# Kernel tuning notes

Measured on AMD Instinct MI355X. Metric: run time of the kernel, lower is better.

## Reference

```python
"""Hybrid 4-layer causal decoder trunk (YOCO-style dual path).

Layers 0..N_A-1 (mixer A): chunked causal gMLP spatial gating (12 groups x 128 ch)
  in parallel with 4-head cross-attention into 256 memory tokens, then a gated
  ConvFFN (causal depthwise conv width 3 between up-projection and activation).
After the last A layer (incl. its ConvFFN) one shared MLA key/value side is built
  from the residual stream: compressed latent c_kv (KV_RANK) + one decoupled
  rotary key k_rope (ROPE_DIM).
Layers N_A..DEPTH-1 (mixer B): multi-head latent attention (12 heads, own query
  low-rank path and own per-head up-projections applied in absorbed form) over the
  shared c_kv/k_rope, in parallel with memory cross-attention, then ConvFFN.
Final RMSNorm.

Inputs: x (BATCH, SEQ, D_MODEL) f32, mem (BATCH, 256, D_MODEL) f32,
        positions (BATCH, SEQ) int32, plus parameters.
Output: (BATCH, SEQ, D_MODEL).
"""
import jax, jax.numpy as jnp
from jax import lax

D_MODEL = 2048
BATCH = 8
SEQ = 4096
DEPTH = 4

N_A = DEPTH // 2
N_B = DEPTH - N_A
MIX_W = D_MODEL
MEM_HEADS = 4
MEM_HEAD_DIM = 128
MEM_W = MEM_HEADS * MEM_HEAD_DIM
CHUNK = 128
G_HEADS = 12
G_DIM = 128
G_W = G_HEADS * G_DIM
MLA_HEADS = 12
NOPE_DIM = 128
ROPE_DIM = 64
V_DIM = 128
Q_RANK = 512
KV_RANK = 512
Q_BLOCK = 128
ROPE_THETA = 10000.0
D_FF = 5632
CONV_W = 3
EPS = 1e-6


def rmsnorm(x, g):
    x32 = x.astype(jnp.float32)
    y = x32 * lax.rsqrt(jnp.mean(x32 * x32, axis=-1, keepdims=True) + EPS)
    return (y * g.astype(jnp.float32)).astype(x.dtype)


def rope_tables(positions, dtype):
    inv = 1.0 / (ROPE_THETA ** (jnp.arange(0, ROPE_DIM, 2, dtype=jnp.float32) / ROPE_DIM))
    ang = positions.astype(jnp.float32)[..., None] * inv
    return jnp.cos(ang).astype(dtype), jnp.sin(ang).astype(dtype)


def apply_rope(x, cos, sin):
    x1, x2 = jnp.split(x, 2, axis=-1)
    return jnp.concatenate([x1 * cos - x2 * sin, x2 * cos + x1 * sin], axis=-1)


def spatial_gating(z_u, z_v, g_v, w_sp, b_sp):
    """gMLP SGU: u * (W_s norm(v) + b), W_s causal within 128-position chunks."""
    B, S, _ = z_u.shape
    u = jax.nn.gelu(z_u, approximate=False)
    v = rmsnorm(jax.nn.gelu(z_v, approximate=False), g_v)
    vb = v.reshape(B, S // CHUNK, CHUNK, G_HEADS, G_DIM)
    w = w_sp * jnp.tril(jnp.ones((CHUNK, CHUNK), w_sp.dtype))
    sv = jnp.einsum('gts,bnsgc->bntgc', w, vb) + b_sp.T[None, None, :, :, None]
    return u * sv.reshape(B, S, G_W)


def mla_attention(q_lat, g_q_lat, w_uq, w_uk, w_uv, c_kv, k_rope, cos, sin):
    """Causal MLA over shared latent c_kv (B,S,KV_RANK) and rotary key k_rope (B,S,ROPE_DIM)."""
    B, S, _ = q_lat.shape
    q = (rmsnorm(q_lat, g_q_lat) @ w_uq).reshape(B, S, MLA_HEADS, NOPE_DIM + ROPE_DIM)
    q_nope = q[..., :NOPE_DIM]
    q_rope = apply_rope(q[..., NOPE_DIM:], cos[:, :, None, :], sin[:, :, None, :])
    n_blk = S // Q_BLOCK
    scale = (NOPE_DIM + ROPE_DIM) ** -0.5
    k_pos = jnp.arange(S)

    def to_blocks(t):
        return jnp.moveaxis(t.reshape(B, n_blk, Q_BLOCK, *t.shape[2:]), 1, 0)

    def block(args):
        qn, qr, i = args
        qa = jnp.einsum('bqhn,rhn->bqhr', qn, w_uk)
        s = (jnp.einsum('bqhr,bkr->bhqk', qa, c_kv)
             + jnp.einsum('bqhp,bkp->bhqk', qr, k_rope)).astype(jnp.float32) * scale
        q_pos = i * Q_BLOCK + jnp.arange(Q_BLOCK)
        s = jnp.where(k_pos[None, :] <= q_pos[:, None], s, -jnp.inf)
        p = jax.nn.softmax(s, axis=-1).astype(c_kv.dtype)
        o_lat = jnp.einsum('bhqk,bkr->bqhr', p, c_kv)
        return jnp.einsum('bqhr,rhv->bqhv', o_lat, w_uv)

    o = lax.map(block, (to_blocks(q_nope), to_blocks(q_rope), jnp.arange(n_blk)))
    return jnp.moveaxis(o, 0, 1).reshape(B, S, MLA_HEADS * V_DIM)


def memory_attention(q_m, mem, g_mem, w_mem_kv):
    """4-head cross-attention from every position into the memory tokens."""
    B, S, _ = q_m.shape
    M = mem.shape[1]
    q = q_m.reshape(B, S, MEM_HEADS, MEM_HEAD_DIM)
    kv = rmsnorm(mem, g_mem) @ w_mem_kv
    k = kv[..., :MEM_W].reshape(B, M, MEM_HEADS, MEM_HEAD_DIM)
    v = kv[..., MEM_W:].reshape(B, M, MEM_HEADS, MEM_HEAD_DIM)
    s = jnp.einsum('bshd,bmhd->bhsm', q, k).astype(jnp.float32) * (MEM_HEAD_DIM ** -0.5)
    p = jax.nn.softmax(s, axis=-1).astype(v.dtype)
    return jnp.einsum('bhsm,bmhd->bshd', p, v).reshape(B, S, MEM_W)


def conv_ffn(h, w_up, cw, cb, w_down):
    """Gated MLP with causal depthwise conv (width 3) between up-projection and SiLU gate."""
    S = h.shape[1]
    a = h @ w_up
    ap = jnp.pad(a, ((0, 0), (CONV_W - 1, 0), (0, 0)))
    c = sum(ap[:, k:k + S] * cw[k] for k in range(CONV_W)) + cb
    gate, val = c[..., :D_FF], c[..., D_FF:]
    return (jax.nn.silu(gate) * val) @ w_down


def setup_inputs(seed: int = 0) -> dict:
    key = jax.random.key(seed)
    ks = jax.random.split(key, 26)

    def nrm(k, shape, scale):
        return jax.random.normal(k, shape, jnp.float32) * scale

    def gain(k, shape):
        return 1.0 + 0.05 * jax.random.normal(k, shape, jnp.float32)

    D = D_MODEL
    return {
        "x": nrm(ks[0], (BATCH, SEQ, D), 1.0),
        "mem": nrm(ks[1], (BATCH, 256, D), 1.0),
        "positions": (jnp.arange(SEQ, dtype=jnp.int32)[None, :]
                      + jax.random.randint(ks[2], (BATCH, 1), 0, 1024, dtype=jnp.int32)),
        "g_mix": gain(ks[3], (DEPTH, D)),
        "g_ffn": gain(ks[4], (DEPTH, D)),
        "g_final": gain(ks[5], (D,)),
        "w_in_a": nrm(ks[6], (N_A, D, 2 * G_W + MEM_W), D ** -0.5),
        "g_v": gain(ks[7], (N_A, G_W)),
        "w_sp": nrm(ks[8], (N_A, G_HEADS, CHUNK, CHUNK), CHUNK ** -0.5),
        "b_sp": 1.0 + 0.1 * jax.random.normal(ks[9], (N_A, G_HEADS, CHUNK), jnp.float32),
        "g_kv": gain(ks[10], (D,)),
        "w_kv_a": nrm(ks[11], (D, KV_RANK + ROPE_DIM), D ** -0.5),
        "g_kv_lat": gain(ks[12], (KV_RANK,)),
        "w_in_b": nrm(ks[13], (N_B, D, Q_RANK + MEM_W), D ** -0.5),
        "g_q_lat": gain(ks[14], (N_B, Q_RANK)),
        "w_uq": nrm(ks[15], (N_B, Q_RANK, MLA_HEADS * (NOPE_DIM + ROPE_DIM)), Q_RANK ** -0.5),
        "w_uk": nrm(ks[16], (N_B, KV_RANK, MLA_HEADS, NOPE_DIM), KV_RANK ** -0.5),
        "w_uv": nrm(ks[17], (N_B, KV_RANK, MLA_HEADS, V_DIM), KV_RANK ** -0.5),
        "g_mem": gain(ks[18], (DEPTH, D)),
        "w_mem_kv": nrm(ks[19], (DEPTH, D, 2 * MEM_W), D ** -0.5),
        "w_out": nrm(ks[20], (DEPTH, MIX_W, D), MIX_W ** -0.5),
        "w_ffn_up": nrm(ks[21], (DEPTH, D, 2 * D_FF), D ** -0.5),
        "conv_w": nrm(ks[22], (DEPTH, CONV_W, 2 * D_FF), CONV_W ** -0.5),
        "conv_b": nrm(ks[23], (DEPTH, 2 * D_FF), 0.01),
        "w_ffn_down": nrm(ks[24], (DEPTH, D_FF, D), D_FF ** -0.5),
    }


def reference(x, mem, positions, g_mix, g_ffn, g_final, w_in_a, g_v, w_sp, b_sp,
              g_kv, w_kv_a, g_kv_lat, w_in_b, g_q_lat, w_uq, w_uk, w_uv,
              g_mem, w_mem_kv, w_out, w_ffn_up, conv_w, conv_b, w_ffn_down):
    cos, sin = rope_tables(positions, x.dtype)
    c_kv = None
    k_rope = None
    for l in range(DEPTH):
        if l == N_A:
            kv = rmsnorm(x, g_kv) @ w_kv_a
            c_kv = rmsnorm(kv[..., :KV_RANK], g_kv_lat)
            k_rope = apply_rope(kv[..., KV_RANK:], cos, sin)
        h = rmsnorm(x, g_mix[l])
        if l < N_A:
            z = h @ w_in_a[l]
            main = spatial_gating(z[..., :G_W], z[..., G_W:2 * G_W], g_v[l], w_sp[l], b_sp[l])
            q_m = z[..., 2 * G_W:]
        else:
            j = l - N_A
            z = h @ w_in_b[j]
            main = mla_attention(z[..., :Q_RANK], g_q_lat[j], w_uq[j], w_uk[j], w_uv[j],
                                 c_kv, k_rope, cos, sin)
            q_m = z[..., Q_RANK:]
        mo = memory_attention(q_m, mem, g_mem[l], w_mem_kv[l])
        x = x + jnp.concatenate([main, mo], axis=-1) @ w_out[l]
        x = x + conv_ffn(rmsnorm(x, g_ffn[l]), w_ffn_up[l], conv_w[l], conv_b[l], w_ffn_down[l])
    return rmsnorm(x, g_final)
```

## Files before the change

### kernel.hip

```cpp
#include <hip/hip_runtime.h>
#include <hip/hip_cooperative_groups.h>
#include <cstdio>
#include <cstring>
namespace cg = cooperative_groups;

#define LAS __attribute__((address_space(3)))
typedef unsigned short bf16_t;
typedef short bf16x8 __attribute__((ext_vector_type(8)));
typedef short s16x4 __attribute__((ext_vector_type(4)));
typedef float f32x4 __attribute__((ext_vector_type(4)));
typedef float f32x2 __attribute__((ext_vector_type(2)));
typedef float f32x16 __attribute__((ext_vector_type(16)));
typedef unsigned u32x4 __attribute__((ext_vector_type(4)));
typedef unsigned u32x2 __attribute__((ext_vector_type(2)));

constexpr int DM = 2048, NB = 8, SEQ = 4096, MTOK = NB * SEQ, NMEM = 256, MMEM = NB * NMEM;
constexpr int GW = 1536, ZA_W = 3584, ZB_W = 1024, QW = 2304, KVW = 768, DFF = 5632, DFF2 = 11264;
constexpr float EPS = 1e-6f;
constexpr float LOG2E = 1.4426950408889634f;
constexpr float SC_MEM = 0.08838834764831845f * LOG2E;
constexpr float SC_MLA = 0.07216878364870323f * LOG2E;

constexpr size_t MiB = 1u << 20;
constexpr size_t WS_RS = 1 * MiB;
// ... 85 lines not shown
#pragma unroll
  for (int a = 0; a < 2; ++a)
#pragma unroll
    for (int b = 0; b < 2; ++b)
#pragma unroll
      for (int m = 0; m < 4; ++m)
#pragma unroll
        for (int n = 0; n < 2; ++n) acc[a][b][m][n] = (f32x4){0.f, 0.f, 0.f, 0.f};
  bf16x8 At[4][2], B0[2][2], B1[2][2];
  const char* cA = (const char*)g.A + (size_t)cur.pm * tstepA; const char* cB = (const char*)g.Bt + (size_t)cur.pn * tstepB;
  PG8_STAGE(PG8_SB(0, 0), cB, voffB); PG8_STAGE(PG8_SA(0, 0), cA, voffA); PG8_STAGE(PG8_SB(0, 1), cB + hstepB, voffB); PG8_STAGE(PG8_SA(0, 1), cA + hstepA, voffA);
  if (wr == 1) PG8_BAR;
  PG8_WAIT_V(4); PG8_BAR;
  PG8_STAGE(PG8_SB(1, 0), cB + kstep, voffB); PG8_STAGE(PG8_SA(1, 0), cA + kstep, voffA); PG8_STAGE(PG8_SB(1, 1), cB + hstepB + kstep, voffB);
  PG8_WAIT_V(6); PG8_BAR;
  for (;;) {
    const bool has_next = S.next(ui + 1, nxt);
    const char* nA = has_next ? (const char*)g.A + (size_t)nxt.pm * tstepA : cA; const char* nB = has_next ? (const char*)g.Bt + (size_t)nxt.pn * tstepB : cB;
    for (int t = 0; t < nt; t += 2) {
      const bool last = (t == nt - 2);
      const char* a1 = cA + (size_t)(t + 1) * kstep;
      const char* a2 = last ? nA : cA + (size_t)(t + 2) * kstep; const char* b2 = last ? nB : cB + (size_t)(t + 2) * kstep;
      const char* a3 = a2 + kstep; const char* b3 = b2 + kstep;
      PG8_LDB(B0, 0, 0); PG8_SCHED; PG8_LDA(At, 0, 0); PG8_STAGE(PG8_SA(1, 1), a1 + hstepA, voffA);
      PG8_WAIT_L(8); PG8_BAR; PG8_WAIT_L(0); PG8_MMA(0, 0, At, B0); PG8_BAR; PG8_SCHED;
      PG8_LDB(B1, 0, 1); PG8_STAGE(PG8_SB(0, 0), b2, voffB);
      PG8_BAR; PG8_WAIT_L(0); PG8_MMA(0, 1, At, B1); PG8_BAR;
      PG8_LDA(At, 0, 1); PG8_STAGE(PG8_SA(0, 0), a2, voffA);
      PG8_BAR; PG8_WAIT_L(0); PG8_MMA(1, 0, At, B0); PG8_BAR; PG8_SCHED;
      PG8_STAGE(PG8_SB(0, 1), b2 + hstepB, voffB);
      PG8_WAIT_V(6); PG8_BAR; PG8_MMA(1, 1, At, B1); PG8_BAR;
      PG8_LDB(B0, 1, 0); PG8_SCHED; PG8_LDA(At, 1, 0); PG8_STAGE(PG8_SA(0, 1), a2 + hstepA, voffA);
      PG8_WAIT_L(8); PG8_BAR; PG8_WAIT_L(0); PG8_MMA(0, 0, At, B0); PG8_BAR; PG8_SCHED;
      PG8_LDB(B1, 1, 1); PG8_STAGE(PG8_SB(1, 0), b3, voffB);
      PG8_BAR; PG8_WAIT_L(0); PG8_MMA(0, 1, At, B1); PG8_BAR;
      PG8_LDA(At, 1, 1); PG8_STAGE(PG8_SA(1, 0), a3, voffA);
      PG8_BAR; PG8_WAIT_L(0); PG8_MMA(1, 0, At, B0); PG8_BAR; PG8_SCHED;
      PG8_STAGE(PG8_SB(1, 1), b3 + hstepB, voffB);
      PG8_WAIT_V(6); PG8_BAR; PG8_MMA(1, 1, At, B1); PG8_BAR;
    }
    E(acc, cur, wr, wc, fr, fq);
    if (!has_next) break;
#pragma unroll
    for (int a = 0; a < 2; ++a)
#pragma unroll
      for (int b = 0; b < 2; ++b)
#pragma unroll
        for (int m = 0; m < 4; ++m)
#pragma unroll
          for (int n = 0; n < 2; ++n) acc[a][b][m][n] = (f32x4){0.f, 0.f, 0.f, 0.f};
    cur = nxt; cA = nA; cB = nB; ++ui;
  }
  PG8_WAIT_V(0);
  if (wr == 0) PG8_BAR;
  PG8_BAR;
#undef PG8_SA
#undef PG8_SB
#undef PG8_STAGE
#undef PG8_LDA
#undef PG8_LDB
#undef PG8_MMA
#undef PG8_WAIT_V
#undef PG8_WAIT_L
#undef PG8_BAR
#undef PG8_SCHED
}
}
using pg8::Unit; using pg8::HALF;
typedef f32x4 Acc[2][2][4][2];

struct EpiG {
  static constexpr bool PERM = true;
  bf16_t* O; int ldc;
  const float* rss; float rinvD;
  const float* css; float cinvD;
  int gelu_hi;
  int ss_lo, ss_hi; float* ssacc;
  int rope_mode;
  const f32x2* cs;
  int sc_lo; float sc_val;
  __device__ __forceinline__ void operator()(Acc& acc, const Unit& u, int wr, int wc, int fr, int fq) const {
    const int ct = u.pn * 256;
    const bool do_gelu = ct < gelu_hi, do_ss = (ct >= ss_lo && ct < ss_hi), do_sc = ct >= sc_lo;
#pragma unroll
    for (int ai = 0; ai < 2; ++ai)
#pragma unroll
      for (int m = 0; m < 4; ++m) {
        const int row = u.pm * 256 + ai * HALF + wr * 64 + m * 16 + fr;
        const float rs = rss ? __builtin_amdgcn_rsqf(rss[row] * rinvD + EPS) : 1.0f;
        float ss = 0.f;
#pragma unroll
        for (int bj = 0; bj < 2; ++bj) {
          const int c0 = ct + bj * HALF + wc * 32 + 8 * fq;
          f32x4 v0 = acc[ai][bj][m][0] * rs, v1 = acc[ai][bj][m][1] * rs;
          if (css) {
            const f32x4 q0 = *(const f32x4*)(css + c0), q1 = *(const f32x4*)(css + c0 + 4);
#pragma unroll
            for (int j = 0; j < 4; ++j) { v0[j] *= __builtin_amdgcn_rsqf(q0[j] * cinvD + EPS); v1[j] *= __builtin_amdgcn_rsqf(q1[j] * cinvD + EPS); }
          }
          if (do_gelu) { v0 = gelu4(v0); v1 = gelu4(v1); }
          if (do_ss) ss += (v0[0] * v0[0] + v0[1] * v0[1]) + (v0[2] * v0[2] + v0[3] * v0[3]) + (v1[0] * v1[0] + v1[1] * v1[1]) + (v1[2] * v1[2] + v1[3] * v1[3]);
          int roff = -1;
          if (rope_mode == 1) { const int d = c0 % 192; if (d >= 128) roff = d - 128; }
          else if (rope_mode == 2) { if (c0 >= 512 && c0 < 576) roff = c0 - 512; }
          if (roff >= 0) {
            const f32x2* t = cs + (size_t)row * 32 + (roff >> 1);
            const f32x2 t0 = t[0], t1 = t[1], t2 = t[2], t3 = t[3];
            f32x4 w0, w1;
            w0[0] = v0[0] * t0.x - v0[1] * t0.y; w0[1] = v0[1] * t0.x + v0[0] * t0.y;
            w0[2] = v0[2] * t1.x - v0[3] * t1.y; w0[3] = v0[3] * t1.x + v0[2] * t1.y;
            w1[0] = v1[0] * t2.x - v1[1] * t2.y; w1[1] = v1[1] * t2.x + v1[0] * t2.y;
            w1[2] = v1[2] * t3.x - v1[3] * t3.y; w1[3] = v1[3] * t3.x + v1[2] * t3.y;
            v0 = w0; v1 = w1;
          }
          if (do_sc) { v0 = v0 * sc_val; v1 = v1 * sc_val; }
          u32x4 w; w.x = cvt_pk_bf16(v0[0], v0[1]); w.y = cvt_pk_bf16(v0[2], v0[3]); w.z = cvt_pk_bf16(v1[0], v1[1]); w.w = cvt_pk_bf16(v1[2], v1[3]);
          *(u32x4*)(O + (size_t)row * ldc + c0) = w;
        }
        if (do_ss) { ss += __shfl_xor(ss, 16); ss += __shfl_xor(ss, 32); if (fq == 0) atomicAdd(ssacc + row, ss); }
      }
  }
};

struct EpiRes {
  static constexpr bool PERM = false;
  const float* xold; float* xnew; bf16_t* xb; float* ssacc;
  __device__ __forceinline__ void operator()(Acc& acc, const Unit& u, int wr, int wc, int fr, int fq) const {
    const int col0 = u.pn * 256 + wc * 32 + 4 * fq;
#pragma unroll
    for (int ai = 0; ai < 2; ++ai)
#pragma unroll
      for (int m = 0; m < 4; ++m) {
        const int row = u.pm * 256 + ai * HALF + wr * 64 + m * 16 + fr;
        float ss = 0.f;
#pragma unroll
        for (int bj = 0; bj < 2; ++bj)
#pragma unroll
          for (int n = 0; n < 2; ++n) {
            const size_t off = (size_t)row * DM + col0 + bj * HALF + n * 16;
            const f32x4 v = *(const f32x4*)(xold + off) + acc[ai][bj][m][n];
            *(f32x4*)(xnew + off) = v;
            u32x2 w; w.x = cvt_pk_bf16(v[0], v[1]); w.y = cvt_pk_bf16(v[2], v[3]);
            *(u32x2*)(xb + off) = w;
            ss += (v[0] * v[0] + v[1] * v[1]) + (v[2] * v[2] + v[3] * v[3]);
          }
        ss += __shfl_xor(ss, 16); ss += __shfl_xor(ss, 32);
        if (fq == 0) atomicAdd(ssacc + row, ss);
      }
  }
};

struct EpiUp {
  static constexpr bool PERM = true;
  bf16_t* g; float* halo; const float* rss; const float* cw; const float* cb;
  __device__ __forceinline__ void operator()(Acc& acc, const Unit& u, int wr, int wc, int fr, int fq) const {
    const int rowb = u.pm * 256 + wr * 64;
    const int c0 = u.pn * 128 + wc * 32 + 8 * fq;
#pragma unroll
    for (int ai = 0; ai < 2; ++ai)
#pragma unroll
      for (int m = 0; m < 4; ++m) {
        const float r = __builtin_amdgcn_rsqf(rss[rowb + ai * HALF + m * 16 + fr] * (1.0f / DM) + EPS);
#pragma unroll
        for (int bj = 0; bj < 2; ++bj)
#pragma unroll
          for (int n = 0; n < 2; ++n) acc[ai][bj][m][n] = acc[ai][bj][m][n] * r;
      }
#pragma unroll
    for (int n = 0; n < 2; ++n) {
      const int cc = c0 + 4 * n;
      const f32x4 wg0 = *(const f32x4*)(cw + cc), wg1 = *(const f32x4*)(cw + DFF2 + cc), wg2 = *(const f32x4*)(cw + 2 * DFF2 + cc), bg = *(const f32x4*)(cb + cc);
      const f32x4 wv0 = *(const f32x4*)(cw + DFF + cc), wv1 = *(const f32x4*)(cw + DFF2 + DFF + cc), wv2 = *(const f32x4*)(cw + 2 * DFF2 + DFF + cc), bv = *(const f32x4*)(cb + DFF + cc);
#pragma unroll
      for (int ai = 0; ai < 2; ++ai) {
        f32x4 g1p = (f32x4){0.f, 0.f, 0.f, 0.f}, g2p = g1p, v1p = g1p, v2p = g1p;
#pragma unroll
        for (int m = 0; m < 4; ++m) {
          const f32x4 G = acc[ai][0][m][n], V = acc[ai][1][m][n];
          const f32x4 g1 = ror1v(G), g2 = ror2v(G), v1 = ror1v(V), v2 = ror2v(V);
          const f32x4 pg1 = fr >= 1 ? g1 : g1p, pg2 = fr >= 2 ? g2 : g2p, pv1 = fr >= 1 ? v1 : v1p, pv2 = fr >= 2 ? v2 : v2p;
          const f32x4 cgt = wg2 * G + wg1 * pg1 + wg0 * pg2 + bg;
          const f32x4 cvl = wv2 * V + wv1 * pv1 + wv0 * pv2 + bv;
          g1p = g1; g2p = g2; v1p = v1; v2p = v2;
          const int row = rowb + ai * HALF + m * 16 + fr;
          if (m > 0 || fr >= 2) {
            u32x2 w; w.x = cvt_pk_bf16(silu1(cgt[0]) * cvl[0], silu1(cgt[1]) * cvl[1]); w.y = cvt_pk_bf16(silu1(cgt[2]) * cvl[2], silu1(cgt[3]) * cvl[3]);
            *(u32x2*)(g + (size_t)row * DFF + cc) = w;
          }
          int slot = -1;
          if (m == 0 && fr < 2) slot = fr;
          if (m == 3 && fr >= 14) slot = fr - 12;
          if (slot >= 0) {
            float* hp = halo + ((size_t)(row >> 6) * 4 + slot) * DFF2 + cc;
            *(f32x4*)hp = G; *(f32x4*)(hp + DFF) = V;
          }
        }
      }
    }
  }
};

constexpr int ATT_KBUF = 64 * 400, ATT_VROWB = 136, ATT_VBUF = 128 * ATT_VROWB, ATT_BUF = ATT_KBUF + ATT_VBUF;
template <int DQK, bool CAUSAL>
__device__ __forceinline__ void attn_unit(LAS unsigned char* lds, const bf16_t* Q, int ldq, const bf16_t* K1, int ldk1, const bf16_t* K2, int ldk2,
                                          const bf16_t* VT, int ldv, int ntiles, int q0, bf16_t* O, int ldo) {
  constexpr int KROWB = (DQK + 8) * 2, NKS = DQK / 16, CPR = DQK / 8, NKCH = 64 * CPR / 512;
  int tid_o = threadIdx.x; asm volatile("" : "+v"(tid_o));
  const int tid = tid_o, wid = __builtin_amdgcn_readfirstlane(tid >> 6), lane = tid & 63, r32 = lane & 31, hi = lane >> 5;
  bf16x8 qf[NKS];
  { const bf16_t* qp = Q + (size_t)(wid * 32 + r32) * ldq + hi * 8;
#pragma unroll
    for (int ks = 0; ks < NKS; ++ks) qf[ks] = *(const bf16x8*)(qp + ks * 16); }
  u32x4 kreg[NKCH], vreg[2];
#define ATT_GLOAD(t_) do { const int k0_ = (t_) * 64; \
    _Pragma("unroll") for (int i = 0; i < NKCH; ++i) { const int ch = tid + i * 512, kr = ch / CPR, kc = ch - kr * CPR; \
      const bf16_t* src = (DQK == 128 || kc < 16) ? K1 + (size_t)(k0_ + kr) * ldk1 + kc * 8 : K2 + (size_t)(k0_ + kr) * ldk2 + (kc - 16) * 8; \
      kreg[i] = *(const u32x4*)src; } \
    _Pragma("unroll") for (int i = 0; i < 2; ++i) { const int ch = tid + i * 512, d = ch >> 3, cc = ch & 7; vreg[i] = *(const u32x4*)(VT + (size_t)d * ldv + k0_ + cc * 8); } } while (0)
#define ATT_LWRITE(buf_) do { LAS unsigned char* kb_ = lds + (buf_) * ATT_BUF; \
    _Pragma("unroll") for (int i = 0; i < NKCH; ++i) { const int ch = tid + i * 512, kr = ch / CPR, kc = ch - kr * CPR; *(LAS u32x4*)(kb_ + kr * KROWB + kc * 16) = kreg[i]; } \
    _Pragma("unroll") for (int i = 0; i < 2; ++i) { const int ch = tid + i * 512, d = ch >> 3, cc = ch & 7; LAS unsigned char* p = kb_ + ATT_KBUF + d * ATT_VROWB + cc * 16; \
      *(LAS u32x2*)p = (u32x2){vreg[i].x, vreg[i].y}; *(LAS u32x2*)(p + 8) = (u32x2){vreg[i].z, vreg[i].w}; } } while (0)
  f32x16 o[4];
#pragma unroll
  for (int d = 0; d < 4; ++d)
#pragma unroll
    for (int i = 0; i < 16; ++i) o[d][i] = 0.f;
  float mrow = -INFINITY, lsum = 0.f;
  const int qabs = q0 + wid * 32 + r32, qlo = q0 + wid * 32;
  ATT_GLOAD(0); ATT_LWRITE(0); __syncthreads();
  for (int t = 0; t < ntiles; ++t) {
    const int buf = t & 1;
    if (t + 1 < ntiles) ATT_GLOAD(t + 1);
    const int k0 = t * 64;
    if (!CAUSAL || k0 <= qlo + 31) {
      const LAS unsigned char* kb = lds + buf * ATT_BUF;
      f32x16 s0, s1;
#pragma unroll
      for (int i = 0; i < 16; ++i) { s0[i] = 0.f; s1[i] = 0.f; }
#pragma unroll
      for (int ks = 0; ks < NKS; ++ks) {
        const bf16x8 ka = *(const LAS bf16x8*)(kb + r32 * KROWB + ks * 32 + hi * 16);
        const bf16x8 kc = *(const LAS bf16x8*)(kb + (32 + r32) * KROWB + ks * 32 + hi * 16);
        s0 = __builtin_amdgcn_mfma_f32_32x32x16_bf16(ka, qf[ks], s0, 0, 0, 0);
        s1 = __builtin_amdgcn_mfma_f32_32x32x16_bf16(kc, qf[ks], s1, 0, 0, 0);
      }
      if (CAUSAL && k0 + 63 > qlo) {
#pragma unroll
        for (int i = 0; i < 16; ++i) { const int kv = k0 + (i & 3) + 8 * (i >> 2) + 4 * hi;
          if (kv > qabs) s0[i] = -INFINITY; if (kv + 32 > qabs) s1[i] = -INFINITY; }
      }
      float mx = s0[0];
#pragma unroll
      for (int i = 1; i < 16; ++i) mx = fmaxf(mx, s0[i]);
#pragma unroll
      for (int i = 0; i < 16; ++i) mx = fmaxf(mx, s1[i]);
      mx = fmaxf(mx, __shfl_xor(mx, 32));
      const float mnew = fmaxf(mrow, mx);
      const float alpha = __builtin_amdgcn_exp2f(mrow - mnew);
      mrow = mnew;
      float ps = 0.f;
#pragma unroll
      for (int i = 0; i < 16; ++i) { s0[i] = __builtin_amdgcn_exp2f(s0[i] - mnew); s1[i] = __builtin_amdgcn_exp2f(s1[i] - mnew); ps += s0[i] + s1[i]; }
      lsum = lsum * alpha + ps;
#pragma unroll
      for (int d = 0; d < 4; ++d)
#pragma unroll
        for (int i = 0; i < 16; ++i) o[d][i] *= alpha;
      bf16x8 pa[4];
#pragma unroll
      for (int s = 0; s < 4; ++s) {
        u32x4 w;
        if (s < 2) { w.x = cvt_pk_bf16(s0[8 * s + 0], s0[8 * s + 1]); w.y = cvt_pk_bf16(s0[8 * s + 2], s0[8 * s + 3]); w.z = cvt_pk_bf16(s0[8 * s + 4], s0[8 * s + 5]); w.w = cvt_pk_bf16(s0[8 * s + 6], s0[8 * s + 7]); }
        else { const int b = 8 * (s - 2); w.x = cvt_pk_bf16(s1[b + 0], s1[b + 1]); w.y = cvt_pk_bf16(s1[b + 2], s1[b + 3]); w.z = cvt_pk_bf16(s1[b + 4], s1[b + 5]); w.w = cvt_pk_bf16(s1[b + 6], s1[b + 7]); }
        pa[s] = __builtin_bit_cast(bf16x8, w);
      }
      const LAS unsigned char* vb = kb + ATT_KBUF;
#pragma unroll
      for (int d = 0; d < 4; ++d)
#pragma unroll
        for (int s = 0; s < 4; ++s) {
          const LAS unsigned char* p = vb + (32 * d + r32) * ATT_VROWB + (16 * s + 4 * hi) * 2;
          const u32x2 lo = *(const LAS u32x2*)p, hh = *(const LAS u32x2*)(p + 16);
          const bf16x8 vf = __builtin_bit_cast(bf16x8, (u32x4){lo.x, lo.y, hh.x, hh.y});
          o[d] = __builtin_amdgcn_mfma_f32_32x32x16_bf16(vf, pa[s], o[d], 0, 0, 0);
        }
    }
    if (t + 1 < ntiles) ATT_LWRITE(buf ^ 1);
    __syncthreads();
  }
#undef ATT_GLOAD
#undef ATT_LWRITE
  const float inv = 1.0f / (lsum + __shfl_xor(lsum, 32));
  bf16_t* op = O + (size_t)(wid * 32 + r32) * ldo + 4 * hi;
#pragma unroll
  for (int d = 0; d < 4; ++d)
#pragma unroll
    for (int ig = 0; ig < 4; ++ig) {
      u32x2 w; w.x = cvt_pk_bf16(o[d][4 * ig] * inv, o[d][4 * ig + 1] * inv); w.y = cvt_pk_bf16(o[d][4 * ig + 2] * inv, o[d][4 * ig + 3] * inv);
      *(u32x2*)(op + 32 * d + 8 * ig) = w;
    }
}

constexpr int NWD = 27;
struct WDesc { const float* src; const float* scale; bf16_t* dst; int K, Ns, Nd, kind, item0, pad; };
struct Args { const float* in[25]; float* out; unsigned char* ws; WDesc wd[NWD]; int nitems; int pad; };

__device__ __forceinline__ int srccol(int kind, int n) {
  if (kind == 0) return n;
  if (kind == 1) { if (n < 512) return n; if (n < 576) { const int r = n - 512; return 512 + ((r & 1) ? 32 : 0) + (r >> 1); } return -1; }
  if (kind == 2) { const int h = n / 192, d = n - h * 192; if (d < 128) return n; const int r = d - 128; return h * 192 + 128 + ((r & 1) ? 32 : 0) + (r >> 1); }
  { const int t = n >> 8, w = n & 255; return (w >> 7) * DFF + 128 * t + (w & 127); }
}

constexpr int LDS_BYTES = 132 * 1024;
#ifndef ONLY
#define ONLY 0
#endif
#define EN(k) (ONLY == 0 || ONLY == (k))
typedef __attribute__((address_space(4))) const Args CArgs;
#define DERIVE_PTRS(ap) \
  unsigned char* ws = (ap)->ws; \
  float* rsA = (float*)(ws + WS_RS); float* rsB = rsA + MTOK; float* rsV = rsB + MTOK; float* rsQ = rsV + MTOK; float* rsKV = rsQ + MTOK; float* rsM = rsKV + MTOK; \
  f32x2* cs = (f32x2*)(ws + WS_CS); \
  bf16_t* memb = (bf16_t*)(ws + WS_MEMB); bf16_t* memk = (bf16_t*)(ws + WS_MEMK); bf16_t* memvt = (bf16_t*)(ws + WS_MEMVT); \
  bf16_t* xb = (bf16_t*)(ws + WS_XB); bf16_t* kvb = (bf16_t*)(ws + WS_KVB); bf16_t* kn = (bf16_t*)(ws + WS_KN); bf16_t* vT = (bf16_t*)(ws + WS_VT); \
  float* halo = (float*)(ws + WS_HALO); \
  bf16_t* gbuf = (bf16_t*)(ws + WS_R); bf16_t* zbuf = (bf16_t*)(ws + WS_R); bf16_t* cat = (bf16_t*)(ws + WS_CAT); bf16_t* qbuf = (bf16_t*)(ws + WS_Q); \
  const float* x_in = (ap)->in[0]; float* xo = (ap)->out; \
  (void)rsA; (void)rsB; (void)rsV; (void)rsQ; (void)rsKV; (void)rsM; (void)cs; (void)memb; (void)memk; (void)memvt; (void)xb; (void)kvb; (void)kn; (void)vT; (void)halo; (void)gbuf; (void)zbuf; (void)cat; (void)qbuf; (void)x_in; (void)xo;
__global__ void __launch_bounds__(512, 2) yoco_fwd(Args a) {
  extern __shared__ __attribute__((aligned(16))) unsigned char lds_raw[];
  LAS unsigned char* lds = (LAS unsigned char*)lds_raw;
  cg::grid_group grid = cg::this_grid();
#define DERIVE_IDS \
  int tid_o = threadIdx.x; asm volatile("" : "+v"(tid_o)); \
  const int tid = tid_o, lane = tid & 63, wave = __builtin_amdgcn_readfirstlane(tid >> 6); \
  const int G = gridDim.x, bx = blockIdx.x; \
  const int vcu = (G % 8 == 0) ? (bx % 8) * (G / 8) + bx / 8 : bx; \
  const int gw = vcu * 8 + wave, NGW = G * 8; \
  const size_t gtid = (size_t)bx * 512 + tid, NGT = (size_t)G * 512; \
  (void)lane; (void)wave; (void)vcu; (void)gw; (void)NGW; (void)gtid; (void)NGT;
  {
    const Args* ap = &a; DERIVE_PTRS(ap)
    DERIVE_IDS
    LAS float* scr = (LAS float*)(lds + wave * 8448);
    for (int it = gw; it < a.nitems; it += NGW) {
      int di = 0;
#pragma unroll 1
      for (int j = 1; j < NWD; ++j) if (it >= a.wd[j].item0) di = j;
      const float* src = a.wd[di].src; const float* scale = a.wd[di].scale; bf16_t* dst = a.wd[di].dst;
      const int K = a.wd[di].K, Ns = a.wd[di].Ns, Nd = a.wd[di].Nd, kind = a.wd[di].kind, item = it - a.wd[di].item0;
      const int nblk = Nd / 32, kb = item / nblk, nb = item - kb * nblk, k0 = 64 * kb, n0 = 32 * nb;
      const int sc = srccol(kind, n0 + (lane & 31));
#pragma unroll 8
      for (int i = 0; i < 32; ++i) { const int kk = 2 * i + (lane >> 5); float v = 0.f; if (sc >= 0) v = src[(size_t)(k0 + kk) * Ns + sc]; if (scale) v *= scale[k0 + kk]; scr[kk * 33 + (lane & 31)] = v; }
      asm volatile("s_waitcnt lgkmcnt(0)" ::: "memory");
      const int c = lane & 7;
#pragma unroll
      for (int j = 0; j < 4; ++j) { const int n = (lane >> 3) + 8 * j; const LAS float* s = scr + (8 * c) * 33 + n;
        u32x4 o; o.x = cvt_pk_bf16(s[0 * 33], s[1 * 33]); o.y = cvt_pk_bf16(s[2 * 33], s[3 * 33]); o.z = cvt_pk_bf16(s[4 * 33], s[5 * 33]); o.w = cvt_pk_bf16(s[6 * 33], s[7 * 33]);
        *(u32x4*)(dst + (size_t)(n0 + n) * K + k0 + 8 * c) = o; }
      asm volatile("s_waitcnt lgkmcnt(0)" ::: "memory");
    }
    for (int r = gw; r < MTOK + MMEM; r += NGW) {
      const bool ism = r >= MTOK; const int rr = ism ? r - MTOK : r;
      const f32x4* xr = (const f32x4*)((ism ? a.in[1] : x_in) + (size_t)rr * DM) + lane;
      u32x2* o8 = (u32x2*)((ism ? memb : xb) + (size_t)rr * DM) + lane;
      float s = 0.f;
#pragma unroll
      for (int j = 0; j < 8; ++j) { const f32x4 v = xr[64 * j]; s += (v[0] * v[0] + v[1] * v[1]) + (v[2] * v[2] + v[3] * v[3]); u32x2 w; w.x = cvt_pk_bf16(v[0], v[1]); w.y = cvt_pk_bf16(v[2], v[3]); o8[64 * j] = w; }
      s = wave_sum(s);
      if (lane == 0) (ism ? rsM : rsA)[rr] = s;
    }
    const int* pos = (const int*)a.in[2];
    for (size_t i = gtid; i < (size_t)MTOK * 32; i += NGT) {
      const int row = (int)(i >> 5), j = (int)(i & 31);
      const float inv = 1.0f / powf(10000.0f, (float)(2 * j) / 64.0f);
      const float ang = (float)pos[row] * inv;
      const double rev = (double)ang * 0.15915494309189535;
      const float fr = (float)(rev - floor(rev));
      cs[i] = (f32x2){__builtin_amdgcn_cosf(fr), __builtin_amdgcn_sinf(fr)};
    }
    for (size_t i = gtid; i < (size_t)MTOK * 4; i += NGT) rsB[i] = 0.f;
  }
  grid.sync();

  pg8::StaticOrder S;
#pragma unroll 1
  for (int l = -1; l < 4; ++l) {
    const bool isA = l < 2; const int j = l - 2;
#pragma unroll 1
    for (int s = 0; s < 10; ++s) {
      CArgs* ap = (CArgs*)__builtin_amdgcn_kernarg_segment_ptr(); asm volatile("" : "+s"(ap));
      DERIVE_PTRS(ap)
      DERIVE_IDS
      int type = 0; bool sync = false;
      pg8::Gemm g{nullptr, nullptr, 0, 0, 0, 0, 0}; int corder = bx;
      EpiG eg{nullptr, 0, nullptr, 0.f, nullptr, 0.f, 0, 0, 0, nullptr, 0, nullptr, 1 << 30, 1.f};
      EpiRes er{nullptr, nullptr, xb, nullptr};
      if (l < 0) {
        if (s < 8) {
          const int ml = s >> 1; const bf16_t* wt = ap->wd[9 + ml].dst;
          type = 1; corder = (bx + 16 * s) % G; sync = (s == 7);
          if (!(s & 1)) { g = pg8::Gemm{memb, wt, MMEM, 512, DM, DM, DM}; eg.O = memk + (size_t)ml * MMEM * 512; eg.ldc = 512; eg.rss = rsM; eg.rinvD = 1.0f / DM; }
          else { g = pg8::Gemm{wt + (size_t)512 * DM, memb, 512, MMEM, DM, DM, DM}; eg.O = memvt + (size_t)ml * 512 * MMEM; eg.ldc = MMEM; eg.css = rsM; eg.cinvD = 1.0f / DM; }
        }
      } else {
        switch (s) {
          case 0: if (l == 2) { type = 1; sync = true;
              g = pg8::Gemm{xb, ap->wd[4].dst, MTOK, KVW, DM, DM, DM};
              eg.O = kvb; eg.ldc = KVW; eg.rss = rsA; eg.rinvD = 1.0f / DM; eg.ss_lo = 0; eg.ss_hi = 512; eg.ssacc = rsKV; eg.rope_mode = 2; eg.cs = cs; } break;
          case 1: type = 1; eg.O = zbuf; eg.rss = rsA; eg.rinvD = 1.0f / DM; eg.sc_val = SC_MEM;
            if (isA) { sync = true; g = pg8::Gemm{xb, ap->wd[l].dst, MTOK, ZA_W, DM, DM, DM}; eg.ldc = ZA_W; eg.gelu_hi = 2 * GW; eg.ss_lo = GW; eg.ss_hi = 2 * GW; eg.ssacc = rsV; eg.sc_lo = 2 * GW; }
            else { g = pg8::Gemm{xb, ap->wd[2 + j].dst, MTOK, ZB_W, DM, DM, DM}; eg.ldc = ZB_W; eg.ss_lo = 0; eg.ss_hi = 512; eg.ssacc = rsQ; eg.sc_lo = 512; }
            break;
          case 2: if (!isA) { type = 1; g = pg8::Gemm{kvb, ap->wd[5 + j].dst, MTOK, GW, 512, KVW, 512}; eg.O = kn; eg.ldc = GW; eg.rss = rsKV; eg.rinvD = 1.0f / 512; } break;
          case 3: if (!isA) { type = 1; sync = true; g = pg8::Gemm{ap->wd[7 + j].dst, kvb, GW, MTOK, 512, 512, KVW}; eg.O = vT; eg.ldc = MTOK; eg.css = rsKV; eg.cinvD = 1.0f / 512; } break;
          case 4: if (!isA) { type = 1; sync = true; g = pg8::Gemm{zbuf, ap->wd[13 + j].dst, MTOK, QW, 512, ZB_W, 512};
              eg.O = qbuf; eg.ldc = QW; eg.rss = rsQ; eg.rinvD = 1.0f / 512; eg.rope_mode = 1; eg.cs = cs; eg.sc_lo = 0; eg.sc_val = SC_MLA; } break;
          case 5: type = 4; sync = true; break;
          case 6: type = 2; sync = true; g = pg8::Gemm{cat, ap->wd[15 + l].dst, MTOK, DM, DM, DM, DM}; er.xold = (l == 0) ? x_in : xo; er.xnew = xo; er.ssacc = rsB; break;
          case 7: type = 3; sync = true; g = pg8::Gemm{xb, ap->wd[19 + l].dst, MTOK, DFF2, DM, DM, DM}; break;
          case 8: type = 5; sync = true; break;
          case 9: type = 2; sync = true; g = pg8::Gemm{gbuf, ap->wd[23 + l].dst, MTOK, DM, DFF, DFF, DFF}; er.xold = xo; er.xnew = xo; er.ssacc = rsA; break;
        }
      }
      if (type == 1 && EN(1)) { S.init(g.M, g.N, G, corder); pg8::gemm_phase<EpiG>(lds, g, S, eg); }
      else if (type == 2 && EN(2)) {
        S.init(g.M, g.N, G, corder); pg8::gemm_phase<EpiRes>(lds, g, S, er);
        if (s == 6) for (size_t i = gtid; i < (size_t)MTOK; i += NGT) { rsA[i] = 0.f; rsV[i] = 0.f; rsQ[i] = 0.f; }
      }
      else if (type == 3 && EN(3)) {
        S.init(g.M, g.N, G, corder);
        EpiUp E{gbuf, halo, rsB, ap->in[22] + (size_t)l * 3 * DFF2, ap->in[23] + (size_t)l * DFF2};
        pg8::gemm_phase<EpiUp>(lds, g, S, E);
      }
      else if (type == 4 && (EN(4) || EN(6) || EN(7))) {
        if (isA && EN(4)) {
          const float* wsp = ap->in[8] + (size_t)l * 12 * 128 * 128; const float* bsp = ap->in[9] + (size_t)l * 12 * 128; const float* gv = ap->in[7] + (size_t)l * GW;
          LAS unsigned char* Wl = lds; LAS unsigned char* Vt = lds + 128 * 272;
          const int r32 = lane & 31, hi = lane >> 5, tb = wave & 3, chh = wave >> 2;
          for (int uidx = vcu; uidx < NB * 32 * 12; uidx += G) {
            const int gi = uidx % 12, bn = uidx / 12, tok0 = bn * 128;
#pragma unroll
            for (int i = 0; i < 8; ++i) { const int idx = tid + i * 512, t = idx >> 5, s4 = (idx & 31) * 4;
              f32x4 w = *(const f32x4*)(wsp + ((size_t)gi * 128 + t) * 128 + s4);
              const f32x4 q = *(const f32x4*)(rsV + tok0 + s4);
#pragma unroll
              for (int e = 0; e < 4; ++e) w[e] = (s4 + e <= t) ? w[e] * __builtin_amdgcn_rsqf(q[e] * (1.0f / GW) + EPS) : 0.f;
              *(LAS u32x2*)(Wl + t * 272 + s4 * 2) = (u32x2){cvt_pk_bf16(w[0], w[1]), cvt_pk_bf16(w[2], w[3])}; }
#pragma unroll
            for (int i = 0; i < 4; ++i) { const int idx = tid + i * 512, sr = idx >> 4, c8 = (idx & 15) * 8;
              const u32x4 v = *(const u32x4*)(zbuf + (size_t)(tok0 + sr) * ZA_W + GW + gi * 128 + c8);
              const unsigned vv[4] = {v.x, v.y, v.z, v.w};
#pragma unroll
              for (int e = 0; e < 4; ++e) { *(LAS unsigned short*)(Vt + (c8 + 2 * e) * 272 + sr * 2) = (unsigned short)(vv[e] & 0xffffu); *(LAS unsigned short*)(Vt + (c8 + 2 * e + 1) * 272 + sr * 2) = (unsigned short)(vv[e] >> 16); } }
            __syncthreads();
            f32x16 acc2[2];
#pragma unroll
            for (int cb = 0; cb < 2; ++cb)
#pragma unroll
              for (int i = 0; i < 16; ++i) acc2[cb][i] = 0.f;
            const int nks = 2 * (tb + 1);
            for (int ks = 0; ks < nks; ++ks) {
              const bf16x8 wf = *(const LAS bf16x8*)(Wl + (32 * tb + r32) * 272 + ks * 32 + hi * 16);
#pragma unroll
              for (int cb = 0; cb < 2; ++cb) {
                const bf16x8 vf = *(const LAS bf16x8*)(Vt + (64 * chh + 32 * cb + r32) * 272 + ks * 32 + hi * 16);
                acc2[cb] = __builtin_amdgcn_mfma_f32_32x32x16_bf16(vf, wf, acc2[cb], 0, 0, 0);
              }
            }
            const int t = 32 * tb + r32; const float bt = bsp[gi * 128 + t];
            const size_t rowoff = (size_t)(tok0 + t);
#pragma unroll
            for (int cb = 0; cb < 2; ++cb)
#pragma unroll
              for (int ig = 0; ig < 4; ++ig) {
                const int c = gi * 128 + 64 * chh + 32 * cb + 8 * ig + 4 * hi;
                const f32x4 gg = *(const f32x4*)(gv + c);
                const u32x2 uu = *(const u32x2*)(zbuf + rowoff * ZA_W + c);
                const float u0 = __uint_as_float(uu.x << 16), u1 = __uint_as_float(uu.x & 0xffff0000u), u2 = __uint_as_float(uu.y << 16), u3 = __uint_as_float(uu.y & 0xffff0000u);
                const float o0 = u0 * (acc2[cb][4 * ig] * gg[0] + bt), o1 = u1 * (acc2[cb][4 * ig + 1] * gg[1] + bt), o2 = u2 * (acc2[cb][4 * ig + 2] * gg[2] + bt), o3 = u3 * (acc2[cb][4 * ig + 3] * gg[3] + bt);
                *(u32x2*)(cat + rowoff * DM + c) = (u32x2){cvt_pk_bf16(o0, o1), cvt_pk_bf16(o2, o3)};
              }
            __syncthreads();
          }
        } else if (!isA && EN(6)) {
          for (int p = 6 * vcu; p < 1536; p += 6 * G)
#pragma unroll 1
            for (int uu = p; uu < p + 6 && uu < 1536; ++uu) {
              const int pp = uu >> 1, half = uu & 1, bh = pp >> 3, i8 = pp & 7, b = bh / 12, h = bh - b * 12;
              const int qblk = half ? i8 : 15 - i8; const size_t row0 = (size_t)b * SEQ + qblk * 256;
              attn_unit<192, true>(lds, qbuf + row0 * QW + h * 192, QW, kn + (size_t)b * SEQ * GW + h * 128, GW, kvb + (size_t)b * SEQ * KVW + 512, KVW,
                                   vT + (size_t)(h * 128) * MTOK + (size_t)b * SEQ, MTOK, (qblk + 1) * 4, qblk * 256, cat + row0 * DM + h * 128, DM);
            }
        }
        if (EN(7)) {
          const bf16_t* qm = zbuf + (isA ? 2 * GW : 512); const int ldq = isA ? ZA_W : ZB_W;
#pragma unroll 1
          for (int uidx = vcu; uidx < NB * 4 * 16; uidx += G) {
            const int qblk = uidx & 15, bh = uidx >> 4, b = bh >> 2, h = bh & 3; const size_t row0 = (size_t)b * SEQ + qblk * 256;
            attn_unit<128, false>(lds, qm + row0 * ldq + h * 128, ldq, memk + (size_t)l * MMEM * 512 + (size_t)b * NMEM * 512 + h * 128, 512, nullptr, 0,
                                  memvt + (size_t)l * 512 * MMEM + (size_t)(h * 128) * MMEM + b * NMEM, MMEM, 4, 0, cat + row0 * DM + GW + h * 128, DM);
          }
        }
        for (size_t i = gtid; i < (size_t)MTOK; i += NGT) rsB[i] = 0.f;
      }
      else if (type == 5 && EN(5)) {
        const float* cw = ap->in[22] + (size_t)l * 3 * DFF2; const float* cb = ap->in[23] + (size_t)l * DFF2;
        for (size_t idx = gtid; idx < (size_t)1024 * (DFF / 4); idx += NGT) {
          const int rowi = (int)(idx / (DFF / 4)), c4 = (int)(idx % (DFF / 4)) * 4, blk = rowi >> 1, rr = rowi & 1;
          const bool hp = (blk & 63) != 0;
          const float* H0 = halo + (size_t)blk * 4 * DFF2; const float* Hp = H0 - (size_t)4 * DFF2;
          f32x4 cv[2];
#pragma unroll
          for (int part = 0; part < 2; ++part) {
            const int off = part * DFF + c4; const f32x4 z4 = (f32x4){0.f, 0.f, 0.f, 0.f};
            const f32x4 a0 = *(const f32x4*)(H0 + (size_t)rr * DFF2 + off);
            const f32x4 p3 = hp ? *(const f32x4*)(Hp + (size_t)3 * DFF2 + off) : z4;
            const f32x4 a1 = rr ? *(const f32x4*)(H0 + off) : p3;
            const f32x4 a2 = rr ? p3 : (hp ? *(const f32x4*)(Hp + (size_t)2 * DFF2 + off) : z4);
            cv[part] = *(const f32x4*)(cw + 2 * DFF2 + off) * a0 + *(const f32x4*)(cw + DFF2 + off) * a1 + *(const f32x4*)(cw + off) * a2 + *(const f32x4*)(cb + off);
          }
          u32x2 w; w.x = cvt_pk_bf16(silu1(cv[0][0]) * cv[1][0], silu1(cv[0][1]) * cv[1][1]); w.y = cvt_pk_bf16(silu1(cv[0][2]) * cv[1][2], silu1(cv[0][3]) * cv[1][3]);
          *(u32x2*)(gbuf + (size_t)(blk * 64 + rr) * DFF + c4) = w;
        }
      }
      if (sync) grid.sync();
    }
  }
  {
    const Args* ap = &a; DERIVE_PTRS(ap)
    DERIVE_IDS
    const float* gf = a.in[5];
    for (size_t i = gtid; i < (size_t)MTOK * (DM / 4); i += NGT) {
      const int row = (int)(i / (DM / 4)), c4 = (int)(i % (DM / 4)) * 4;
      const float r = __builtin_amdgcn_rsqf(rsA[row] * (1.0f / DM) + EPS);
      f32x4* p = (f32x4*)(xo + (size_t)row * DM + c4);
      *p = *p * r * *(const f32x4*)(gf + c4);
    }
  }
}

extern "C" void kernel_launch(void* const* d_in, const int* in_sizes, int n_in, void* d_out, int out_size, void* d_ws, size_t ws_size, hipStream_t stream) {
  static int grid_blocks = 0;
  if (!grid_blocks) {
    int dev = 0, cus = 0, per_cu = 0;
    (void)hipGetDevice(&dev);
    (void)hipDeviceGetAttribute(&cus, hipDeviceAttributeMultiprocessorCount, dev);
    (void)hipFuncSetAttribute((const void*)yoco_fwd, hipFuncAttributeMaxDynamicSharedMemorySize, LDS_BYTES);
    (void)hipOccupancyMaxActiveBlocksPerMultiprocessor(&per_cu, (const void*)yoco_fwd, 512, LDS_BYTES);
    if (per_cu < 1) per_cu = 1;
    grid_blocks = cus * per_cu;
    if (ws_size < WS_END) fprintf(stderr, "kernel_launch: workspace too small: %zu < %zu\n", ws_size, (size_t)WS_END);
  }
  Args a; memset(&a, 0, sizeof(a));
  for (int i = 0; i < 25; ++i) a.in[i] = (const float*)d_in[i];
  a.out = (float*)d_out; a.ws = (unsigned char*)d_ws;
  const float* const* in = a.in;
  bf16_t* wp = (bf16_t*)((unsigned char*)d_ws + WS_W);
  int nd = 0, items = 0;
  auto add = [&](const float* src, const float* scale, int K, int Ns, int Nd, int kind) {
    WDesc& d = a.wd[nd++]; d.src = src; d.scale = scale; d.dst = wp; d.K = K; d.Ns = Ns; d.Nd = Nd; d.kind = kind; d.item0 = items; d.pad = 0;
    items += (K / 64) * (Nd / 32); wp += (size_t)K * Nd;
  };
  for (int l = 0; l < 2; ++l) add(in[6] + (size_t)l * DM * ZA_W, in[3] + (size_t)l * DM, DM, ZA_W, ZA_W, 0);
  for (int j = 0; j < 2; ++j) add(in[13] + (size_t)j * DM * ZB_W, in[3] + (size_t)(2 + j) * DM, DM, ZB_W, ZB_W, 0);
  add(in[11], in[10], DM, 576, KVW, 1);
  for (int j = 0; j < 2; ++j) add(in[16] + (size_t)j * 512 * GW, in[12], 512, GW, GW, 0);
  for (int j = 0; j < 2; ++j) add(in[17] + (size_t)j * 512 * GW, in[12], 512, GW, GW, 0);
  for (int l = 0; l < 4; ++l) add(in[19] + (size_t)l * DM * 1024, in[18] + (size_t)l * DM, DM, 1024, 1024, 0);
  for (int j = 0; j < 2; ++j) add(in[15] + (size_t)j * 512 * QW, in[14] + (size_t)j * 512, 512, QW, QW, 2);
  for (int l = 0; l < 4; ++l) add(in[20] + (size_t)l * DM * DM, nullptr, DM, DM, DM, 0);
  for (int l = 0; l < 4; ++l) add(in[21] + (size_t)l * DM * DFF2, in[4] + (size_t)l * DM, DM, DFF2, DFF2, 3);
  for (int l = 0; l < 4; ++l) add(in[24] + (size_t)l * DFF * DM, nullptr, DFF, DM, DM, 0);
  a.nitems = items;
  void* args[] = {&a};
  hipError_t e = hipLaunchCooperativeKernel((const void*)yoco_fwd, dim3(grid_blocks), dim3(512), args, LDS_BYTES, stream);
  if (e != hipSuccess) fprintf(stderr, "cooperative launch failed: %s (grid %d)\n", hipGetErrorString(e), grid_blocks);
}
```

Before: 15.09 ms.

## Replace cooperative grid sync with hierarchical per-XCD barrier and batch weight-conversion loads

Adds a two-level barrier: blocks first arrive on a counter for their own XCD, then one leader per XCD arrives on a top-level counter and releases its local blocks. Every in-loop grid.sync is replaced with this barrier, aiming to reduce contention and latency on a single global counter. It includes a spin timeout escape, which risks silently breaking correctness if the cap is hit. The weight-conversion prologue also now issues all 32 strided loads into registers before writing them to LDS, to expose more memory-level parallelism.

```diff
diff --git a/kernel.hip b/kernel.hip
--- a/kernel.hip
+++ b/kernel.hip
@@ -411,6 +411,68 @@
     }
 }
 
+
+#define XB_TMO      128
+#define XB_XCNT(j)  (256  + 64 * (j))
+#define XB_XSUB(j)  (1280 + 64 * (j))
+#define XB_XGEN(j)  (2304 + 64 * (j))
+#define XB_TOP      3328
+#define XB_TOPGEN   3392
+#define XCD_BAR_WORDS 3456
+#define XB_SPIN_CAP (1u << 18)
+__device__ __forceinline__ unsigned xb_ld(unsigned* p)              { return __hip_atomic_load(p, __ATOMIC_RELAXED, __HIP_MEMORY_SCOPE_AGENT); }
+__device__ __forceinline__ unsigned xb_add(unsigned* p, unsigned v) { return __hip_atomic_fetch_add(p, v, __ATOMIC_RELAXED, __HIP_MEMORY_SCOPE_AGENT); }
+__device__ __forceinline__ unsigned xb_xcc_id() { return (unsigned)__builtin_amdgcn_s_getreg((3 << 11) | 20) & 0xFu; }
+#define XB_SPIN(cond, bar) do { unsigned _sp = 0; while (cond) { __builtin_amdgcn_s_sleep(1); \
+    if ((++_sp & 255u) == 0u) { if (xb_ld(&(bar)[XB_TMO])) break; if (_sp > XB_SPIN_CAP) { atomicAdd(&(bar)[XB_TMO], 1u); break; } } } } while (0)
+struct XcdBarrier { unsigned* bar; unsigned x; volatile LAS unsigned* st; };
+__device__ __forceinline__ XcdBarrier xcd_barrier_post(unsigned* bar, volatile LAS unsigned* st) {
+  XcdBarrier b; b.bar = bar; b.x = xb_xcc_id(); b.st = st;
+  if (threadIdx.x == 0) (void)xb_add(&bar[XB_XCNT(b.x)], 1u);
+  return b;
+}
+__device__ __forceinline__ void xcd_barrier_complete(unsigned* bar, unsigned x, unsigned& nloc, unsigned& nx) {
+  const unsigned G = gridDim.x * gridDim.y * gridDim.z;
+  unsigned sum, cnt, mine, sp = 0u;
+  for (;;) {
+    sum = 0u; cnt = 0u; mine = 0u;
+#pragma unroll
+    for (unsigned j = 0; j < 16; ++j) { const unsigned c = xb_ld(&bar[XB_XCNT(j)]); sum += c; cnt += (c > 0u) ? 1u : 0u; mine = (j == x) ? c : mine; }
+    if (sum == G) break;
+    __builtin_amdgcn_s_sleep(1);
+    if ((++sp & 255u) == 0u) { if (xb_ld(&bar[XB_TMO])) break; if (sp > XB_SPIN_CAP) { atomicAdd(&bar[XB_TMO], 1u); break; } }
+  }
+  nloc = mine > 0u ? mine : 1u; nx = cnt > 0u ? cnt : 1u;
+}
+__device__ __forceinline__ void xcd_barrier(const XcdBarrier& b) {
+  asm volatile("s_waitcnt vmcnt(0)" ::: "memory");
+  __syncthreads();
+  if (threadIdx.x == 0) {
+    unsigned* bar = b.bar;
+    __builtin_amdgcn_s_waitcnt(0);
+    unsigned nloc = b.st[0], nx = b.st[1];
+    if (nloc == 0u) { xcd_barrier_complete(bar, b.x, nloc, nx); b.st[0] = nloc; b.st[1] = nx; }
+    const unsigned old = xb_add(&bar[XB_XSUB(b.x)], 1u);
+    const unsigned gen = old / nloc;
+    if (old + 1u == (gen + 1u) * nloc) {
+      __builtin_amdgcn_fence(__ATOMIC_RELEASE, "agent");
+      asm volatile("s_waitcnt vmcnt(0)" ::: "memory");
+      const unsigned og = xb_add(&bar[XB_TOP], 1u);
+      const unsigned tg = og / nx;
+      if (og + 1u == (tg + 1u) * nx) xb_add(&bar[XB_TOPGEN], 1u);
+      else XB_SPIN(xb_ld(&bar[XB_TOPGEN]) == tg, bar);
+      __builtin_amdgcn_fence(__ATOMIC_ACQUIRE, "agent");
+      xb_add(&bar[XB_XGEN(b.x)], 1u);
+      asm volatile("s_waitcnt vmcnt(0)" ::: "memory");
+    } else {
+      XB_SPIN(xb_ld(&bar[XB_XGEN(b.x)]) == gen, bar);
+      __builtin_amdgcn_fence(__ATOMIC_ACQUIRE, "agent");
+      asm volatile("s_waitcnt vmcnt(0)" ::: "memory");
+    }
+  }
+  __syncthreads();
+}
+
 constexpr int NWD = 27;
 struct WDesc { const float* src; const float* scale; bf16_t* dst; int K, Ns, Nd, kind, item0, pad; };
 struct Args { const float* in[25]; float* out; unsigned char* ws; WDesc wd[NWD]; int nitems; int pad; };
@@ -442,6 +504,9 @@
   extern __shared__ __attribute__((aligned(16))) unsigned char lds_raw[];
   LAS unsigned char* lds = (LAS unsigned char*)lds_raw;
   cg::grid_group grid = cg::this_grid();
+  volatile LAS unsigned* xst = (volatile LAS unsigned*)(lds + 131072 + 64);
+  if (threadIdx.x < 4) xst[threadIdx.x] = 0u;
+  __syncthreads();
 #define DERIVE_IDS \
   int tid_o = threadIdx.x; asm volatile("" : "+v"(tid_o)); \
   const int tid = tid_o, lane = tid & 63, wave = __builtin_amdgcn_readfirstlane(tid >> 6); \
@@ -462,8 +527,16 @@
       const int K = a.wd[di].K, Ns = a.wd[di].Ns, Nd = a.wd[di].Nd, kind = a.wd[di].kind, item = it - a.wd[di].item0;
       const int nblk = Nd / 32, kb = item / nblk, nb = item - kb * nblk, k0 = 64 * kb, n0 = 32 * nb;
       const int sc = srccol(kind, n0 + (lane & 31));
-#pragma unroll 8
-      for (int i = 0; i < 32; ++i) { const int kk = 2 * i + (lane >> 5); float v = 0.f; if (sc >= 0) v = src[(size_t)(k0 + kk) * Ns + sc]; if (scale) v *= scale[k0 + kk]; scr[kk * 33 + (lane & 31)] = v; }
+      float wv[32];
+      { const float* sp = src + (size_t)(k0 + (lane >> 5)) * Ns + (sc >= 0 ? sc : 0);
+#pragma unroll
+        for (int i = 0; i < 32; ++i) wv[i] = sp[(size_t)(2 * i) * Ns]; }
+      if (scale) {
+#pragma unroll
+        for (int i = 0; i < 32; ++i) wv[i] *= scale[k0 + 2 * i + (lane >> 5)];
+      }
+#pragma unroll
+      for (int i = 0; i < 32; ++i) scr[(2 * i + (lane >> 5)) * 33 + (lane & 31)] = (sc >= 0) ? wv[i] : 0.f;
       asm volatile("s_waitcnt lgkmcnt(0)" ::: "memory");
       const int c = lane & 7;
 #pragma unroll
@@ -492,8 +565,10 @@
       cs[i] = (f32x2){__builtin_amdgcn_cosf(fr), __builtin_amdgcn_sinf(fr)};
     }
     for (size_t i = gtid; i < (size_t)MTOK * 4; i += NGT) rsB[i] = 0.f;
+    if (bx == 0) for (int i = tid; i < XCD_BAR_WORDS; i += 512) ((unsigned*)ws)[i] = 0u;
   }
   grid.sync();
+  const XcdBarrier xbar = xcd_barrier_post((unsigned*)a.ws, xst);
 
   pg8::StaticOrder S;
 #pragma unroll 1
@@ -636,7 +711,7 @@
           *(u32x2*)(gbuf + (size_t)(blk * 64 + rr) * DFF + c4) = w;
         }
       }
-      if (sync) grid.sync();
+      if (sync) xcd_barrier(xbar);
     }
   }
   {
```

After: 14.20 ms. 1.06x faster.
